# Kernel tuning notes

Measured on AMD Instinct MI355X. Metric: run time of the kernel, lower is better.

The kernel has to match this reference:

```python
"""Hybrid diffusion / flow-matching backbone: DEPTH layers of a trunk with parallel head groups.

Each layer: adaLN-modulated sandwich RMSNorm around (a) a token-mixing sub-layer whose mixing width
is split between a multi-scale pooling mixer (PoolFormer style, 4 channel groups, windows 2/4/8/16,
centred, cumulative-sum form) and 2-D neighbourhood attention over the latent grid (NATTEN style,
min(8,ROWS) x 16 clamped window, learned 2-D relative position bias, plus all context keys in the same
softmax), concatenated into one output projection; and (b) a squared-ReLU MLP. Context tokens are an
un-noised prefix sharing all layer weights, modulated by c_ctx, and read only context tokens.

Inputs: x (BATCH, SEQ, D_MODEL), c (BATCH, D_MODEL), ctx (BATCH, CTX_LEN, D_MODEL), c_ctx (D_MODEL,),
plus per-layer parameters stacked on a leading DEPTH axis. Output: latent stream (BATCH, SEQ, D_MODEL).
"""
import jax, jax.numpy as jnp
from jax import lax
import numpy as np

D_MODEL = 1024
BATCH = 8
SEQ = 4096
DEPTH = 4

GRID_W = 64
CTX_LEN = 256
MIX_WIDTH = D_MODEL
POOL_WIDTH = MIX_WIDTH // 2
N_POOL_GROUPS = 4
POOL_GROUP_DIM = POOL_WIDTH // N_POOL_GROUPS
POOL_WINDOWS = (2, 4, 8, 16)
ATTN_WIDTH = MIX_WIDTH - POOL_WIDTH
N_HEADS = 8
HEAD_DIM = ATTN_WIDTH // N_HEADS
NA_KH = 8
NA_KW = 16
NA_QB = 16
NA_KB = 32
NA_NCB = GRID_W // NA_QB
D_FF = 4 * D_MODEL
N_MOD = 6
EPS = 1e-6


def _rmsnorm(x, g):
    x32 = x.astype(jnp.float32)
    y = x32 * lax.rsqrt(jnp.mean(x32 * x32, axis=-1, keepdims=True) + EPS)
    return (y * g.astype(jnp.float32)).astype(x.dtype)


def _modulate(x, gain, shift, scale):
    return _rmsnorm(x, gain) * (1 + scale) + shift


def _project(h, w_in_l):
    p = h @ w_in_l
    B, L, _ = p.shape
    u = p[..., :POOL_WIDTH]
    q, k, v = jnp.split(p[..., POOL_WIDTH:], 3, axis=-1)
    shp = (B, L, N_HEADS, HEAD_DIM)
    return u, q.reshape(shp), k.reshape(shp), v.reshape(shp)


def _pool_mixer(u, pool_w, pool_scale):
    B, L, _ = u.shape
    u32 = u.reshape(B, L, N_POOL_GROUPS, POOL_GROUP_DIM).astype(jnp.float32)
    cs = jnp.concatenate([jnp.zeros_like(u32[:, :1]), jnp.cumsum(u32, axis=1)], axis=1)
    t = jnp.arange(L)
    diffs = []
    for g, w in enumerate(POOL_WINDOWS):
        lo = w // 2
        hi = w - 1 - lo
        start = jnp.clip(t - lo, 0, L)
        end = jnp.clip(t + hi + 1, 0, L)
        count = (end - start).astype(jnp.float32)[None, :, None]
        diffs.append((cs[:, end, g] - cs[:, start, g]) / count - u32[:, :, g])
    d = jnp.stack(diffs, axis=2).astype(u.dtype)
    y = jnp.einsum('blgc,gcd->blgd', d, pool_w)
    return y.reshape(B, L, POOL_WIDTH) * pool_scale


def _na_column_tables():
    qcol = np.arange(GRID_W).reshape(NA_NCB, NA_QB)
    q_start = np.clip(qcol - NA_KW // 2, 0, GRID_W - NA_KW)
    kc0 = np.clip(np.arange(NA_NCB) * NA_QB - NA_KW // 2, 0, GRID_W - NA_KB)
    col_idx = kc0[:, None] + np.arange(NA_KB)
    kc = col_idx[:, None, :]
    mask = (kc >= q_start[:, :, None]) & (kc < q_start[:, :, None] + NA_KW)
    dc = np.clip(kc - qcol[:, :, None] + NA_KW - 1, 0, 2 * NA_KW - 2)
    return col_idx.astype(np.int32), mask, dc.astype(np.int32)


def _neighbourhood_attention(q, k, v, k_ctx, v_ctx, rpb):
    B, L, H, Dh = q.shape
    rows = L // GRID_W
    kh = min(NA_KH, rows)
    col_np, mask_np, dc_np = _na_column_tables()
    col_idx = jnp.asarray(col_np)
    col_mask = jnp.asarray(mask_np)[:, :, None, :]
    dc_idx = jnp.asarray(dc_np)[:, :, None, :]
    qg = q.reshape(B, rows, GRID_W, H, Dh)
    kg = k.reshape(B, rows, GRID_W, H, Dh)
    vg = v.reshape(B, rows, GRID_W, H, Dh)
    scale = Dh ** -0.5
    n_loc = kh * NA_KB

    def row_block(r):
        rs = jnp.clip(r - kh // 2, 0, rows - kh)
        q_r = lax.dynamic_index_in_dim(qg, r, axis=1, keepdims=False).reshape(B, NA_NCB, NA_QB, H, Dh)
        k_b = lax.dynamic_slice_in_dim(kg, rs, kh, axis=1)[:, :, col_idx]
        v_b = lax.dynamic_slice_in_dim(vg, rs, kh, axis=1)[:, :, col_idx]
        s_loc = jnp.einsum('bnqhd,brnkhd->bhnqrk', q_r, k_b).astype(jnp.float32) * scale
        dr_idx = rs + jnp.arange(kh) - r + (NA_KH - 1)
        bias = rpb[:, dr_idx[None, None, :, None], dc_idx]
        s_loc = jnp.where(col_mask, s_loc + bias.astype(jnp.float32), -jnp.inf)
        s_ctx = jnp.einsum('bnqhd,bkhd->bhnqk', q_r, k_ctx).astype(jnp.float32) * scale
        s = jnp.concatenate([s_loc.reshape(B, H, NA_NCB, NA_QB, n_loc), s_ctx], axis=-1)
        p = jax.nn.softmax(s, axis=-1).astype(v.dtype)
        p_loc = p[..., :n_loc].reshape(B, H, NA_NCB, NA_QB, kh, NA_KB)
        p_ctx = p[..., n_loc:]
        o = (jnp.einsum('bhnqrk,brnkhd->bnqhd', p_loc, v_b)
             + jnp.einsum('bhnqk,bkhd->bnqhd', p_ctx, v_ctx))
        return o.reshape(B, GRID_W, H, Dh)

    out = lax.map(row_block, jnp.arange(rows))
    return jnp.moveaxis(out, 0, 1).reshape(B, L, H * Dh)


def _context_attention(q, k, v):
    B, C, H, Dh = q.shape
    s = jnp.einsum('bqhd,bkhd->bhqk', q, k).astype(jnp.float32) * (Dh ** -0.5)
    p = jax.nn.softmax(s, axis=-1).astype(v.dtype)
    return jnp.einsum('bhqk,bkhd->bqhd', p, v).reshape(B, C, H * Dh)


def _sq_relu_mlp(h, w1, w2):
    return jnp.square(jax.nn.relu(h @ w1)) @ w2


def setup_inputs(seed: int = 0) -> dict:
    key = jax.random.key(seed)
    ks = jax.random.split(key, 17)
    D = D_MODEL
    nrm = jax.random.normal
    return {
        'x': nrm(ks[0], (BATCH, SEQ, D), jnp.float32),
        'c': nrm(ks[1], (BATCH, D), jnp.float32),
        'ctx': nrm(ks[2], (BATCH, CTX_LEN, D), jnp.float32),
        'c_ctx': nrm(ks[3], (D,), jnp.float32),
        'w_mod': nrm(ks[4], (DEPTH, D, N_MOD * D), jnp.float32) * (0.5 * D ** -0.5),
        'b_mod': nrm(ks[5], (DEPTH, N_MOD * D), jnp.float32) * 0.02,
        'g_pre_mix': 1.0 + 0.1 * nrm(ks[6], (DEPTH, D), jnp.float32),
        'g_post_mix': 1.0 + 0.1 * nrm(ks[7], (DEPTH, D), jnp.float32),
        'g_pre_mlp': 1.0 + 0.1 * nrm(ks[8], (DEPTH, D), jnp.float32),
        'g_post_mlp': 1.0 + 0.1 * nrm(ks[9], (DEPTH, D), jnp.float32),
        'w_in': nrm(ks[10], (DEPTH, D, POOL_WIDTH + 3 * ATTN_WIDTH), jnp.float32) * D ** -0.5,
        'pool_w': nrm(ks[11], (DEPTH, N_POOL_GROUPS, POOL_GROUP_DIM, POOL_GROUP_DIM), jnp.float32) * POOL_GROUP_DIM ** -0.5,
        'pool_scale': 1.0 + 0.1 * nrm(ks[12], (DEPTH, POOL_WIDTH), jnp.float32),
        'rpb': 0.1 * nrm(ks[13], (DEPTH, N_HEADS, 2 * NA_KH - 1, 2 * NA_KW - 1), jnp.float32),
        'w_out': nrm(ks[14], (DEPTH, MIX_WIDTH, D), jnp.float32) * MIX_WIDTH ** -0.5,
        'w_mlp_in': nrm(ks[15], (DEPTH, D, D_FF), jnp.float32) * D ** -0.5,
        'w_mlp_out': nrm(ks[16], (DEPTH, D_FF, D), jnp.float32) * D_FF ** -0.5,
    }


def reference(x, c, ctx, c_ctx, w_mod, b_mod, g_pre_mix, g_post_mix, g_pre_mlp, g_post_mlp,
              w_in, pool_w, pool_scale, rpb, w_out, w_mlp_in, w_mlp_out):
    for l in range(DEPTH):
        last = l == DEPTH - 1
        mod_x = (jax.nn.silu(c) @ w_mod[l] + b_mod[l])[:, None, :]
        mod_c = jax.nn.silu(c_ctx) @ w_mod[l] + b_mod[l]
        sh1, sc1, gt1, sh2, sc2, gt2 = jnp.split(mod_x, N_MOD, axis=-1)
        csh1, csc1, cgt1, csh2, csc2, cgt2 = jnp.split(mod_c, N_MOD, axis=-1)

        h_x = _modulate(x, g_pre_mix[l], sh1, sc1)
        h_c = _modulate(ctx, g_pre_mix[l], csh1, csc1)
        u_x, q_x, k_x, v_x = _project(h_x, w_in[l])
        u_c, q_c, k_c, v_c = _project(h_c, w_in[l])
        attn_x = _neighbourhood_attention(q_x, k_x, v_x, k_c, v_c, rpb[l])
        mix_x = jnp.concatenate([_pool_mixer(u_x, pool_w[l], pool_scale[l]), attn_x], axis=-1) @ w_out[l]
        x = x + gt1 * _rmsnorm(mix_x, g_post_mix[l])
        y_x = _sq_relu_mlp(_modulate(x, g_pre_mlp[l], sh2, sc2), w_mlp_in[l], w_mlp_out[l])
        x = x + gt2 * _rmsnorm(y_x, g_post_mlp[l])

        if not last:
            attn_c = _context_attention(q_c, k_c, v_c)
            mix_c = jnp.concatenate([_pool_mixer(u_c, pool_w[l], pool_scale[l]), attn_c], axis=-1) @ w_out[l]
            ctx = ctx + cgt1 * _rmsnorm(mix_c, g_post_mix[l])
            y_c = _sq_relu_mlp(_modulate(ctx, g_pre_mlp[l], csh2, csc2), w_mlp_in[l], w_mlp_out[l])
            ctx = ctx + cgt2 * _rmsnorm(y_c, g_post_mlp[l])
    return x
```

## Files before the change

kernel.hip:

```cpp
#include <hip/hip_runtime.h>
#include <hip/hip_cooperative_groups.h>
#include <cstdio>
#include <cstdint>
namespace cg = cooperative_groups;

#ifndef MK_SPLIT
#define MK_SPLIT 0
#endif

#ifndef PROBE_DUP
#define PROBE_DUP 0
#endif
#define LAS __attribute__((address_space(3)))
typedef unsigned short bf16_t;
typedef short bf16x8 __attribute__((ext_vector_type(8)));
typedef float f32x4 __attribute__((ext_vector_type(4)));
typedef float f32x2 __attribute__((ext_vector_type(2)));
typedef unsigned u32x4 __attribute__((ext_vector_type(4)));
typedef unsigned u32x2 __attribute__((ext_vector_type(2)));

constexpr int DM = 1024, NB = 8, SEQ = 4096, CT = 256, DEPTH = 4, FF = 4096, NIN = 2048;
constexpr int ML = NB * SEQ, MC = NB * CT, MT = ML + MC;
constexpr int NMOD = 6 * DM;
constexpr int VTP = MT + 128;
constexpr int PBW = 1536;
constexpr float EPS = 1e-6f;
constexpr int NWAVES = 8, NTHR = 512;

constexpr size_t MiB = 1u << 20;
constexpr size_t WS_MOD = 0;
constexpr size_t WS_SS = 1 * MiB;
constexpr size_t WS_BAR = 3 * MiB + 512 * 1024;
constexpr size_t WS_CTXR = 4 * MiB;
constexpr size_t WS_WIN = 12 * MiB;
constexpr size_t WS_WOUT = 28 * MiB;
constexpr size_t WS_W1 = 36 * MiB;
constexpr size_t WS_W2 = 68 * MiB;
constexpr size_t WS_XN = 100 * MiB;
constexpr size_t WS_H = 168 * MiB;
constexpr size_t WS_PB = WS_H;
constexpr size_t WS_VT = 270 * MiB;
constexpr size_t WS_MIX = 306 * MiB;
constexpr size_t WS_XR = 440 * MiB;
constexpr size_t WS_END = 504 * MiB;
static_assert(WS_PB + (size_t)MT * PBW * 2 <= WS_VT && WS_VT + (size_t)512 * VTP * 2 <= WS_MIX && WS_MIX + (size_t)MT * DM * 2 <= WS_END, "ws");
static_assert(WS_H + (size_t)MT * FF * 2 <= WS_XR && WS_XR + (size_t)ML * DM * 2 <= WS_END && (size_t)8 * MC * DM * 4 <= (size_t)ML * DM * 4, "ws h");

constexpr int LDS_BYTES = 163840;

typedef __bf16 bf16v2 __attribute__((ext_vector_type(2)));
__device__ __forceinline__ unsigned cvt_pk_bf16(float lo, float hi) { const f32x2 v = (f32x2){lo, hi}; return __builtin_bit_cast(unsigned, __builtin_convertvector(v, bf16v2)); }
__device__ __forceinline__ float bf_lo(unsigned w) { return __uint_as_float(w << 16); }
__device__ __forceinline__ float bf_hi(unsigned w) { return __uint_as_float(w & 0xffff0000u); }
template <int CTRL> __device__ __forceinline__ float dpp_f(float v) { return __builtin_bit_cast(float, __builtin_amdgcn_update_dpp(0, __builtin_bit_cast(int, v), CTRL, 0xf, 0xf, false)); }
__device__ __forceinline__ float wave_sum(float v) {
    v += dpp_f<0xB1>(v); v += dpp_f<0x4E>(v); v += dpp_f<0x141>(v); v += dpp_f<0x140>(v);
    v += __shfl_xor(v, 16); v += __shfl_xor(v, 32);
    return v;
}
#define LDS_WAIT() asm volatile("s_waitcnt lgkmcnt(0)" ::: "memory")

namespace pg8 {
constexpr int BM = 256, BK = 64, HALF = 128, HTB = HALF * BK * 2, STAGE_BYTES = 8 * HTB, NXCD = 8, WGM = 8;
__host__ __device__ __forceinline__ int lds_byte(int r, int c) { const int st = (r >> 4) * 2 + (c >> 5), rr = r & 15, cc = c & 31, ob = rr * 64 + cc * 2; return st * 1024 + (ob ^ (((ob >> 9) & 1) << 5)); }
__host__ __device__ __forceinline__ void stage_rc(int b, int& R, int& C) { const int st = b / 1024, sb = b % 1024, swz = sb ^ (((sb >> 9) & 1) << 5); R = (st >> 1) * 16 + swz / 64; C = (st & 1) * 32 + (swz % 64) / 2; }
__host__ __device__ __forceinline__ int perm32(int rho) { const int n = rho >> 4, i = rho & 15; return 8 * (i >> 2) + 4 * n + (i & 3); }

struct Unit { int pm, pn, ks; };
constexpr int KSPLIT = 8;
struct Gemm { const bf16_t* A; const bf16_t* Bt; int K; int nN_main; };

struct StaticOrder {
    int nM, nN, nwg, G, c, nsplit;
    __device__ __forceinline__ void init(int nM_, int nN_, int G_, int c_, int nsplit_ = 0) { nM = nM_; nN = nN_; nwg = nM * nN; G = G_; c = c_; nsplit = nsplit_; }
    __device__ __forceinline__ bool next(int i, Unit& u) const {
        const long L = (long)i * G + c; if (L >= nwg + nsplit * nN * KSPLIT) return false;
        int pm, pn, ks;
        if (L >= nwg) { const int e = (int)L - nwg, cu = e / KSPLIT; ks = e % KSPLIT; pm = nM + cu / nN; pn = cu % nN; }
        else {
            int wgid = (int)L; { const int q = nwg / NXCD, r = nwg % NXCD, xcd = wgid % NXCD, off = wgid / NXCD; wgid = (xcd < r ? xcd * (q + 1) : r * (q + 1) + (xcd - r) * q) + off; }
            const int nig = WGM * nN, gid = wgid / nig, fm = gid * WGM, gsz = (nM - fm) < WGM ? (nM - fm) : WGM;
            pm = fm + ((wgid % nig) % gsz); pn = (wgid % nig) / gsz; ks = -1;
        }
        u.pm = pm; u.pn = pn; u.ks = ks; return true;
    }
};

template <int MODE> struct Epi {
    bf16_t* O; bf16_t* O2; float* part;
    __device__ __forceinline__ void operator()(const f32x4 (&acc)[2][2][4][2], const Unit& u, int wr, int wc, int fr, int fq) const {
        int prow = u.pm, pcol = u.pn; bf16_t* base = O; size_t ldc = (MODE == 0) ? PBW : (MODE == 1 ? DM : FF);
        if (MODE == 0 && u.pn >= 6) { prow = u.pn - 6; pcol = u.pm; base = O2; ldc = VTP; }
        const int row0 = prow * BM + wr * 64 + fr, col0 = pcol * BM + wc * 32 + 8 * fq;
        if (MODE == 1 && u.ks >= 0) {
            float* pb = part + ((size_t)u.ks * MC + (size_t)(row0 - ML)) * DM + col0;
#pragma unroll
            for (int ai = 0; ai < 2; ++ai)
#pragma unroll
                for (int m = 0; m < 4; ++m) { float* rowp = pb + (size_t)(ai * HALF + m * 16) * DM;
#pragma unroll
                    for (int bj = 0; bj < 2; ++bj) { *(f32x4*)(rowp + bj * HALF) = acc[ai][bj][m][0]; *(f32x4*)(rowp + bj * HALF + 4) = acc[ai][bj][m][1]; } }
            return;
        }
#pragma unroll
        for (int ai = 0; ai < 2; ++ai)
#pragma unroll
            for (int m = 0; m < 4; ++m) { bf16_t* rowp = base + (size_t)(row0 + ai * HALF + m * 16) * ldc + col0;
#pragma unroll
                for (int bj = 0; bj < 2; ++bj) { f32x4 v0 = acc[ai][bj][m][0], v1 = acc[ai][bj][m][1];
                    if (MODE == 2) {
#pragma unroll
                        for (int e = 0; e < 4; ++e) { const float a = fmaxf(v0[e], 0.f), b = fmaxf(v1[e], 0.f); v0[e] = a * a; v1[e] = b * b; } }
                    u32x4 w; w.x = cvt_pk_bf16(v0[0], v0[1]); w.y = cvt_pk_bf16(v0[2], v0[3]); w.z = cvt_pk_bf16(v1[0], v1[1]); w.w = cvt_pk_bf16(v1[2], v1[3]);
                    *(u32x4*)(rowp + bj * HALF) = w; } }
    }
};

template <class EpiT, bool ALIGN_EPI>
__device__ __forceinline__ void gemm_phase(LAS unsigned char* lds, const Gemm g, const StaticOrder& S, const EpiT& E, const int tid) {
    const int wid = __builtin_amdgcn_readfirstlane(tid >> 6), lane = tid & 63, wr = wid >> 2, wc = wid & 3, fr = lane & 15, fq = lane >> 4;
    const int K = g.K;
    unsigned voffA[2], voffB[2];
#pragma unroll
    for (int i = 0; i < 2; ++i) { int R, C; stage_rc(tid * 16 + i * 8192, R, C); const int Rb = (R & ~31) + perm32(R & 31);
        voffA[i] = (unsigned)(R * K + C) * 2u; voffB[i] = (unsigned)(Rb * K + C) * 2u; }
    const size_t kstep = (size_t)(BK * 2);
    const size_t hstep = (size_t)HALF * K * 2;
    const size_t tstep = 2 * hstep;
    const unsigned ldsw = (unsigned)wid * 1024u;
    const int aoff = lds_byte(wr * 64 + fr, fq * 8), boff = lds_byte(wc * 32 + fr, fq * 8);
#define PG8_SA(b, h) (((b) * 2 + (h)) * HTB)
#define PG8_SB(b, h) ((4 + (b) * 2 + (h)) * HTB)
#define PG8_STAGE(bufoff, gbase, voff) do { _Pragma("unroll") for (int _i = 0; _i < 2; ++_i) \
        __builtin_amdgcn_global_load_lds((const unsigned*)((const char*)(gbase) + (voff)[_i]), (LAS unsigned*)(lds + (bufoff) + ldsw + _i * 8192), 16, 0, 0); } while (0)
#define PG8_LDA(dst, b, h) do { _Pragma("unroll") for (int m = 0; m < 4; ++m) _Pragma("unroll") for (int k = 0; k < 2; ++k) dst[m][k] = *(const LAS bf16x8*)(lds + PG8_SA(b, h) + aoff + m * 2048 + k * 1024); } while (0)
#define PG8_LDB(dst, b, h) do { _Pragma("unroll") for (int n = 0; n < 2; ++n) _Pragma("unroll") for (int k = 0; k < 2; ++k) dst[n][k] = *(const LAS bf16x8*)(lds + PG8_SB(b, h) + boff + n * 2048 + k * 1024); } while (0)
// ... 13 lines not shown
    for (int a = 0; a < 2; ++a)
#pragma unroll
        for (int b = 0; b < 2; ++b)
#pragma unroll
            for (int m = 0; m < 4; ++m)
#pragma unroll
                for (int n = 0; n < 2; ++n) acc[a][b][m][n] = (f32x4){0.f, 0.f, 0.f, 0.f};
    bf16x8 At[4][2], B0[2][2], B1[2][2];
    const char* cA; const char* cB; PG8_PTRS(cur, cA, cB);
    PG8_STAGE(PG8_SB(0, 0), cB, voffB); PG8_STAGE(PG8_SB(0, 1), cB + hstep, voffB); PG8_STAGE(PG8_SA(0, 0), cA, voffA); PG8_STAGE(PG8_SA(0, 1), cA + hstep, voffA);
    if (wr == 1) PG8_BAR;
    PG8_WAIT_V(2); PG8_BAR;
    PG8_STAGE(PG8_SB(1, 0), cB + kstep, voffB); PG8_STAGE(PG8_SA(1, 0), cA + kstep, voffA); PG8_STAGE(PG8_SB(1, 1), cB + hstep + kstep, voffB);
    PG8_WAIT_V(6); PG8_BAR;
    for (;;) {
        const bool has_next = S.next(ui + 1, nxt);
        const char* nA = cA; const char* nB = cB; if (has_next) PG8_PTRS(nxt, nA, nB);
        const int nt = (cur.ks >= 0) ? (K / KSPLIT) / BK : K / BK;
        for (int t = 0; t < nt; t += 2) {
            const bool last = (t == nt - 2);
            const char* a1 = cA + (size_t)(t + 1) * kstep;
            const char* a2 = last ? nA : cA + (size_t)(t + 2) * kstep; const char* b2 = last ? nB : cB + (size_t)(t + 2) * kstep;
            const char* a3 = a2 + kstep; const char* b3 = b2 + kstep;
            PG8_LDB(B0, 0, 0); PG8_LDB(B1, 0, 1); PG8_SCHED; PG8_LDA(At, 0, 0); PG8_STAGE(PG8_SA(1, 1), a1 + hstep, voffA);
            PG8_WAIT_V(8); PG8_WAIT_L(0); PG8_BAR; PG8_MMA(0, 0, At, B0); PG8_MMA(0, 1, At, B1); PG8_BAR; PG8_SCHED;
            PG8_LDA(At, 0, 1); PG8_STAGE(PG8_SB(0, 0), b2, voffB); PG8_STAGE(PG8_SB(0, 1), b2 + hstep, voffB); PG8_STAGE(PG8_SA(0, 0), a2, voffA);
            PG8_WAIT_V(8); PG8_WAIT_L(0); PG8_BAR; PG8_MMA(1, 0, At, B0); PG8_MMA(1, 1, At, B1); PG8_BAR; PG8_SCHED;
            PG8_LDB(B0, 1, 0); PG8_LDB(B1, 1, 1); PG8_SCHED; PG8_LDA(At, 1, 0); PG8_STAGE(PG8_SA(0, 1), a2 + hstep, voffA);
            PG8_WAIT_V(8); PG8_WAIT_L(0); PG8_BAR; PG8_MMA(0, 0, At, B0); PG8_MMA(0, 1, At, B1); PG8_BAR; PG8_SCHED;
            PG8_LDA(At, 1, 1); PG8_STAGE(PG8_SB(1, 0), b3, voffB); PG8_STAGE(PG8_SB(1, 1), b3 + hstep, voffB); PG8_STAGE(PG8_SA(1, 0), a3, voffA);
            PG8_WAIT_V(8); PG8_WAIT_L(0); PG8_BAR; PG8_MMA(1, 0, At, B0); PG8_MMA(1, 1, At, B1); PG8_BAR; PG8_SCHED;
        }
        if constexpr (ALIGN_EPI) { if (wr == 0) PG8_BAR; }
        E(acc, cur, wr, wc, fr, fq);
        if (!has_next) break;
#pragma unroll
        for (int a = 0; a < 2; ++a)
#pragma unroll
            for (int b = 0; b < 2; ++b)
#pragma unroll
                for (int m = 0; m < 4; ++m)
#pragma unroll
                    for (int n = 0; n < 2; ++n) acc[a][b][m][n] = (f32x4){0.f, 0.f, 0.f, 0.f};
        cur = nxt; cA = nA; cB = nB; ++ui;
        if constexpr (ALIGN_EPI) { if (wr == 1) PG8_BAR; }
    }
    PG8_WAIT_V(0);
    if constexpr (!ALIGN_EPI) { if (wr == 0) PG8_BAR; }
    PG8_BAR;
#undef PG8_SA
#undef PG8_SB
#undef PG8_STAGE
#undef PG8_LDA
#undef PG8_LDB
#undef PG8_MMA
#undef PG8_WAIT_V
#undef PG8_WAIT_L
#undef PG8_BAR
#undef PG8_SCHED
#undef PG8_PTRS
}
}

#define XB_TMO      128
#define XB_XCNT(j)  (256  + 64 * (j))
#define XB_XSUB(j)  (1280 + 64 * (j))
#define XB_XGEN(j)  (2304 + 64 * (j))
// ... 124 lines not shown
#pragma unroll 4
    for (int d = 0; d < 128; ++d) { const float w = wo[d * 64 + n];
#pragma unroll
        for (int c = 0; c < 16; ++c) acc[c] += pw[(cb + c) * 129 + d] * w; }
    bf16_t* dst = (bf16_t*)(p.ws + WS_WOUT) + (size_t)l * DM * DM + (size_t)(n0 + n) * DM + g * 128 + cb;
    u32x4 o0, o1;
    o0.x = cvt_pk_bf16(acc[0], acc[1]); o0.y = cvt_pk_bf16(acc[2], acc[3]); o0.z = cvt_pk_bf16(acc[4], acc[5]); o0.w = cvt_pk_bf16(acc[6], acc[7]);
    o1.x = cvt_pk_bf16(acc[8], acc[9]); o1.y = cvt_pk_bf16(acc[10], acc[11]); o1.z = cvt_pk_bf16(acc[12], acc[13]); o1.w = cvt_pk_bf16(acc[14], acc[15]);
    *(u32x4*)dst = o0; *(u32x4*)(dst + 8) = o1;
    __syncthreads();
}

__device__ __forceinline__ void phase_prologue(const Params& p, LAS unsigned char* lds, int G, int tid, int wave, int lane) {
    for (int it = blockIdx.x; it < DEPTH * 24; it += G) mod_item(p, lds, it, tid, wave, lane);
    for (int it = blockIdx.x; it < DEPTH * 64; it += G) weff_item(p, lds, it, tid, wave, lane);
    LAS float* scr = (LAS float*)(lds + wave * 16384);
    const int gw = blockIdx.x * NWAVES + wave, NGW = G * NWAVES;
    constexpr int I_IN = 16 * 64, I_O = 8 * 32, I_1 = 16 * 128, I_2 = 64 * 32, I_L = I_IN + I_O + I_1 + I_2;
    for (int it = gw; it < DEPTH * I_L; it += NGW) {
        const int l = it / I_L; int r = it % I_L;
        if (r < I_IN) { transpose_item(p.in[I_WIN] + (size_t)l * DM * NIN, NIN, (bf16_t*)(p.ws + WS_WIN) + (size_t)l * NIN * DM, DM, 0, NIN / 32, scr, r, lane); continue; } r -= I_IN;
        if (r < I_O) { transpose_item(p.in[I_WOUT] + (size_t)l * DM * DM + (size_t)512 * DM, DM, (bf16_t*)(p.ws + WS_WOUT) + (size_t)l * DM * DM, DM, 512, DM / 32, scr, r, lane); continue; } r -= I_O;
        if (r < I_1) { transpose_item(p.in[I_W1] + (size_t)l * DM * FF, FF, (bf16_t*)(p.ws + WS_W1) + (size_t)l * FF * DM, DM, 0, FF / 32, scr, r, lane); continue; } r -= I_1;
        transpose_item(p.in[I_W2] + (size_t)l * FF * DM, DM, (bf16_t*)(p.ws + WS_W2) + (size_t)l * DM * FF, FF, 0, DM / 32, scr, r, lane);
    }
}

struct RowArgs {
    const void* xlat; const void* xctx; bool xin_f32;
    void* olat; void* octx; bool xout_f32;
    const float* gpost; const float* mod_cur;
    int gate_off;
    const float* gpre; const float* mod_nxt; int sh_off, sc_off;
    int nrows; bool has_y, write_xn, ctx_split;
};
__device__ __forceinline__ f32x4 bfx4_lo(u32x4 w) { return (f32x4){bf_lo(w.x), bf_hi(w.x), bf_lo(w.y), bf_hi(w.y)}; }
__device__ __forceinline__ f32x4 bfx4_hi(u32x4 w) { return (f32x4){bf_lo(w.z), bf_hi(w.z), bf_lo(w.w), bf_hi(w.w)}; }
__device__ __forceinline__ void phase_rows(const Params& p, const RowArgs& a, int G, int wave, int lane) {
    bf16_t* XN = (bf16_t*)(p.ws + WS_XN);
    const int gw = blockIdx.x * NWAVES + wave, NGW = G * NWAVES;
    f32x4 gpo[4], gpr[4];
#pragma unroll
    for (int j = 0; j < 4; ++j) { const int c = 8 * lane + 512 * (j >> 1) + 4 * (j & 1);
        gpo[j] = a.has_y ? *(const f32x4*)(a.gpost + c) : (f32x4){0.f, 0.f, 0.f, 0.f};
        gpr[j] = a.write_xn ? *(const f32x4*)(a.gpre + c) : (f32x4){0.f, 0.f, 0.f, 0.f}; }
    const int wpb = NGW / NB;
    const bool bmaj = (NGW % NB == 0) && ((SEQ / 2) % wpb == 0);
    const int ppw = bmaj ? (SEQ / 2) / wpb : 0;
    const int nit = bmaj ? ppw + ((a.nrows > ML) ? ((a.nrows - ML) / 2 + NGW - 1) / NGW : 0) : (a.nrows / 2 + NGW - 1) / NGW;
    int cur_rb = -1;
    f32x4 gt[4], sh[4], sc[4];
#pragma unroll 1
    for (int it = 0; it < nit; ++it) {
        int mp;
        if (bmaj) mp = (it < ppw) ? (gw / wpb) * (SEQ / 2) + (gw % wpb) + it * wpb : ML / 2 + gw + (it - ppw) * NGW;
        else mp = gw + it * NGW;
        if (mp >= a.nrows / 2) break;
        const int m0 = 2 * mp; const bool isl = m0 < ML; const int rb = isl ? (m0 >> 12) : 8;
        const size_t xoff = isl ? (size_t)m0 * DM : (size_t)(m0 - ML) * DM;
        const void* xrb = isl ? a.xlat : a.xctx; void* xob = isl ? a.olat : a.octx;
        bf16_t* xn = XN + (size_t)m0 * DM;
        const size_t moff = (size_t)rb * NMOD;
        f32x4 v[2][4], y[2][4];
        if (a.xin_f32) {
#pragma unroll
            for (int u = 0; u < 2; ++u)
#pragma unroll
                for (int j = 0; j < 4; ++j) v[u][j] = *(const f32x4*)((const float*)xrb + xoff + u * DM + 8 * lane + 512 * (j >> 1) + 4 * (j & 1));
        } else {
#pragma unroll
            for (int u = 0; u < 2; ++u)
#pragma unroll
                for (int jb = 0; jb < 2; ++jb) { const u32x4 xw = *(const u32x4*)((const bf16_t*)xrb + xoff + u * DM + 8 * lane + 512 * jb); v[u][2 * jb] = bfx4_lo(xw); v[u][2 * jb + 1] = bfx4_hi(xw); }
        }
        if (a.has_y) {
            if (isl || !a.ctx_split) {
#pragma unroll
                for (int u = 0; u < 2; ++u)
#pragma unroll
                    for (int jb = 0; jb < 2; ++jb) { const u32x4 yw = *(const u32x4*)(xn + u * DM + 8 * lane + 512 * jb); y[u][2 * jb] = bfx4_lo(yw); y[u][2 * jb + 1] = bfx4_hi(yw); }
            } else {
                const float* part = (const float*)p.out;
#pragma unroll
                for (int u = 0; u < 2; ++u)
#pragma unroll
                    for (int j = 0; j < 4; ++j) { const float* pp = part + (size_t)(m0 + u - ML) * DM + 8 * lane + 512 * (j >> 1) + 4 * (j & 1); f32x4 s = *(const f32x4*)pp;
#pragma unroll
                        for (int k = 1; k < pg8::KSPLIT; ++k) s += *(const f32x4*)(pp + (size_t)k * MC * DM);
                        y[u][j] = s; }
            }
        }
        if (rb != cur_rb) {
            cur_rb = rb;
            if (a.has_y) {
#pragma unroll
                for (int j = 0; j < 4; ++j) gt[j] = *(const f32x4*)(a.mod_cur + moff + a.gate_off + 8 * lane + 512 * (j >> 1) + 4 * (j & 1));
            }
            if (a.write_xn) {
#pragma unroll
                for (int j = 0; j < 4; ++j) { const int c = 8 * lane + 512 * (j >> 1) + 4 * (j & 1); sh[j] = *(const f32x4*)(a.mod_nxt + moff + a.sh_off + c); sc[j] = *(const f32x4*)(a.mod_nxt + moff + a.sc_off + c); }
            }
        }
        __builtin_amdgcn_sched_barrier(0);
        if (a.has_y) {
#pragma unroll
            for (int u = 0; u < 2; ++u) {
                float s = 0.f;
#pragma unroll
                for (int j = 0; j < 4; ++j) s += (y[u][j][0] * y[u][j][0] + y[u][j][1] * y[u][j][1]) + (y[u][j][2] * y[u][j][2] + y[u][j][3] * y[u][j][3]);
                const float rstd = rsqrtf(wave_sum(s) * (1.f / DM) + EPS);
#pragma unroll
                for (int j = 0; j < 4; ++j) v[u][j] = v[u][j] + gt[j] * (y[u][j] * rstd * gpo[j]);
                if (a.xout_f32) {
#pragma unroll
                    for (int j = 0; j < 4; ++j) *(f32x4*)((float*)xob + xoff + u * DM + 8 * lane + 512 * (j >> 1) + 4 * (j & 1)) = v[u][j];
                } else {
#pragma unroll
                    for (int jb = 0; jb < 2; ++jb) { u32x4 w; w.x = cvt_pk_bf16(v[u][2 * jb][0], v[u][2 * jb][1]); w.y = cvt_pk_bf16(v[u][2 * jb][2], v[u][2 * jb][3]);
                        w.z = cvt_pk_bf16(v[u][2 * jb + 1][0], v[u][2 * jb + 1][1]); w.w = cvt_pk_bf16(v[u][2 * jb + 1][2], v[u][2 * jb + 1][3]);
                        *(u32x4*)((bf16_t*)xob + xoff + u * DM + 8 * lane + 512 * jb) = w; v[u][2 * jb] = bfx4_lo(w); v[u][2 * jb + 1] = bfx4_hi(w); }
                } }
        }
        if (a.write_xn) {
#pragma unroll
            for (int u = 0; u < 2; ++u) {
                float s2 = 0.f;
#pragma unroll
                for (int j = 0; j < 4; ++j) s2 += (v[u][j][0] * v[u][j][0] + v[u][j][1] * v[u][j][1]) + (v[u][j][2] * v[u][j][2] + v[u][j][3] * v[u][j][3]);
                const float rstd = rsqrtf(wave_sum(s2) * (1.f / DM) + EPS);
#pragma unroll
                for (int jb = 0; jb < 2; ++jb) { const f32x4 h0 = (v[u][2 * jb] * rstd * gpr[2 * jb]) * (sc[2 * jb] + 1.f) + sh[2 * jb], h1 = (v[u][2 * jb + 1] * rstd * gpr[2 * jb + 1]) * (sc[2 * jb + 1] + 1.f) + sh[2 * jb + 1];
                    u32x4 w; w.x = cvt_pk_bf16(h0[0], h0[1]); w.y = cvt_pk_bf16(h0[2], h0[3]); w.z = cvt_pk_bf16(h1[0], h1[1]); w.w = cvt_pk_bf16(h1[2], h1[3]);
                    *(u32x4*)(xn + u * DM + 8 * lane + 512 * jb) = w; } }
        }
    }
}

// ... 165 lines not shown
    }
    __syncthreads();
}

constexpr int NPHASE = 2 + 7 * DEPTH;
__global__ void __launch_bounds__(NTHR) fwd_kernel(Params p) {
    extern __shared__ __attribute__((aligned(16))) unsigned char lds_raw[];
    LAS unsigned char* lds = (LAS unsigned char*)lds_raw;
    const int G = gridDim.x;
    const int ph_hi = p.ph_hi;
    volatile LAS unsigned* xst = (volatile LAS unsigned*)(lds + LDS_BYTES - 16);
    if (threadIdx.x < 4) xst[threadIdx.x] = 0u;
    unsigned* const xbar = (unsigned*)(p.ws + WS_BAR);
    if (blockIdx.x == 0) for (int i = threadIdx.x; i < XCD_BAR_WORDS; i += NTHR) __hip_atomic_store(&xbar[i], 0u, __ATOMIC_RELAXED, __HIP_MEMORY_SCOPE_AGENT);
    __syncthreads();
    XcdBarrier xb; xb.bar = xbar; xb.x = 0; xb.st = xst;
    bool xb_posted = false;
    for (int ph = p.ph_lo; ph < ph_hi; ++ph) {
#if PROBE_DUP
        int ptype = -1; if (ph == 0) ptype = 0; else if (ph >= 2) { const int s_ = (ph - 2) % 7; ptype = (s_ == 0) ? 2 : (s_ == 1) ? 1 : (s_ == 2) ? 3 : (s_ == 4) ? 4 : (s_ == 5) ? 5 : -1; }
        const int nrep = (ptype >= 0 && ((PROBE_DUP >> ptype) & 1)) ? 2 : 1;
        for (int rep = 0; rep < nrep; ++rep) {
        if (rep) __syncthreads();
#endif
        int z = 0; asm volatile("s_mov_b32 %0, 0" : "=s"(z));
        Params q;
#pragma unroll
        for (int i = 0; i < 17; ++i) q.in[i] = p.in[i] + z;
        q.out = p.out + z; q.ws = p.ws + z; q.ph_lo = 0; q.ph_hi = 0;
        const int tid = threadIdx.x + z, lane = tid & 63, wave = __builtin_amdgcn_readfirstlane(tid >> 6);
        const float* mod = (const float*)(q.ws + WS_MOD);
        bf16_t* XN = (bf16_t*)(q.ws + WS_XN);
        bf16_t* ctxr = (bf16_t*)(q.ws + WS_CTXR); bf16_t* xres = (bf16_t*)(q.ws + WS_XR);
        if (ph == 0) phase_prologue(q, lds, G, tid, wave, lane);
        else if (ph == 1) {
            RowArgs a{}; a.xlat = q.in[I_X]; a.xctx = q.in[I_CTX]; a.xin_f32 = true; a.nrows = MT; a.has_y = false; a.write_xn = true;
            a.gpre = q.in[I_GPREMIX]; a.mod_nxt = mod; a.sh_off = 0; a.sc_off = DM;
            phase_rows(q, a, G, wave, lane);
        } else {
            const int l = (ph - 2) / 7, s = (ph - 2) % 7; const bool last = (l == DEPTH - 1);
            const int nMrows = last ? ML / 256 : MT / 256;
            if (s == 0) {
                pg8::Gemm g{XN, (const bf16_t*)(q.ws + WS_WIN) + (size_t)l * NIN * DM, DM, 6};
                pg8::StaticOrder S; S.init(MT / 256, 8, G, (int)blockIdx.x);
                pg8::Epi<0> E{(bf16_t*)(q.ws + WS_PB), (bf16_t*)(q.ws + WS_VT), nullptr};
                pg8::gemm_phase<pg8::Epi<0>, true>(lds, g, S, E, tid);
            } else if (s == 1) {
                phase_mixer(q, lds, l, !last, G, tid, wave, lane, 1 + ((PROBE_DUP >> 8) & 1), 1 + ((PROBE_DUP >> 6) & 1));
            } else if (s == 2) {
                pg8::Gemm g{(const bf16_t*)(q.ws + WS_MIX), (const bf16_t*)(q.ws + WS_WOUT) + (size_t)l * DM * DM, DM, 1 << 30};
                pg8::StaticOrder S; S.init(ML / 256, 4, G, (int)blockIdx.x, last ? 0 : MC / 256);
                pg8::Epi<1> E{XN, nullptr, q.out};
                pg8::gemm_phase<pg8::Epi<1>, true>(lds, g, S, E, tid);
            } else if (s == 3) {
                RowArgs a{}; a.xlat = (l == 0) ? (const void*)q.in[I_X] : (const void*)xres; a.xctx = (l == 0) ? (const void*)q.in[I_CTX] : (const void*)ctxr; a.xin_f32 = (l == 0); a.olat = xres; a.octx = ctxr; a.xout_f32 = false;
                a.gpost = q.in[I_GPOSTMIX] + l * DM; a.mod_cur = mod + (size_t)l * 9 * NMOD; a.gate_off = 2 * DM;
                a.gpre = q.in[I_GPREMLP] + l * DM; a.mod_nxt = a.mod_cur; a.sh_off = 3 * DM; a.sc_off = 4 * DM;
                a.nrows = nMrows * 256; a.has_y = true; a.write_xn = true; a.ctx_split = true;
                phase_rows(q, a, G, wave, lane);
            } else if (s == 4) {
                pg8::Gemm g{XN, (const bf16_t*)(q.ws + WS_W1) + (size_t)l * FF * DM, DM, 1 << 30};
                pg8::StaticOrder S; S.init(nMrows, 16, G, (int)blockIdx.x);
                pg8::Epi<2> E{(bf16_t*)(q.ws + WS_H), nullptr, nullptr};
                pg8::gemm_phase<pg8::Epi<2>, true>(lds, g, S, E, tid);
            } else if (s == 5) {
                pg8::Gemm g{(const bf16_t*)(q.ws + WS_H), (const bf16_t*)(q.ws + WS_W2) + (size_t)l * DM * FF, FF, 1 << 30};
                pg8::StaticOrder S; S.init(ML / 256, 4, G, (int)blockIdx.x, last ? 0 : MC / 256);
                pg8::Epi<1> E{XN, nullptr, q.out};
                pg8::gemm_phase<pg8::Epi<1>, true>(lds, g, S, E, tid);
            } else {
                RowArgs a{}; a.xlat = xres; a.xctx = ctxr; a.xin_f32 = false; a.olat = last ? (void*)q.out : (void*)xres; a.octx = ctxr; a.xout_f32 = last;
                a.gpost = q.in[I_GPOSTMLP] + l * DM; a.mod_cur = mod + (size_t)l * 9 * NMOD; a.gate_off = 5 * DM;
                a.nrows = nMrows * 256; a.has_y = true; a.write_xn = !last; a.ctx_split = true;
                if (!last) { a.gpre = q.in[I_GPREMIX] + (l + 1) * DM; a.mod_nxt = mod + (size_t)(l + 1) * 9 * NMOD; a.sh_off = 0; a.sc_off = DM; }
                phase_rows(q, a, G, wave, lane);
            }
        }
#if PROBE_DUP
        }
#endif
        if (ph + 1 < ph_hi) {
            if (!xb_posted) { cg::this_grid().sync(); xb = xcd_barrier_post(xbar, xst); xb_posted = true; }
            else { xcd_barrier(xb); if (PROBE_DUP & 128) xcd_barrier(xb); }
        }
    }
}

extern "C" void kernel_launch(void* const* d_in, const int* in_sizes, int n_in, void* d_out, int out_size, void* d_ws, size_t ws_size, hipStream_t stream) {
    static int grid = 0;
    if (grid == 0) {
        if (n_in != 17 || in_sizes[0] != ML * DM || out_size != ML * DM || ws_size < WS_END) { fprintf(stderr, "kernel_launch: unexpected shapes (n_in %d, in0 %d, out %d, ws %zu)\n", n_in, n_in > 0 ? in_sizes[0] : -1, out_size, ws_size); grid = -1; return; }
        int dev = 0, cus = 0, per_cu = 0;
        (void)hipGetDevice(&dev);
        (void)hipDeviceGetAttribute(&cus, hipDeviceAttributeMultiprocessorCount, dev);
        if (hipFuncSetAttribute((const void*)fwd_kernel, hipFuncAttributeMaxDynamicSharedMemorySize, LDS_BYTES) != hipSuccess) { fprintf(stderr, "kernel_launch: hipFuncSetAttribute failed\n"); grid = -1; return; }
        if (hipOccupancyMaxActiveBlocksPerMultiprocessor(&per_cu, (const void*)fwd_kernel, NTHR, LDS_BYTES) != hipSuccess || per_cu < 1) { fprintf(stderr, "kernel_launch: occupancy query says %d\n", per_cu); per_cu = 1; }
        (void)hipGetLastError();
        grid = cus * 1;
    }
    if (grid < 0) return;
    Params p{};
    for (int i = 0; i < 17; ++i) p.in[i] = (const float*)d_in[i];
    p.out = (float*)d_out; p.ws = (unsigned char*)d_ws;
#if MK_SPLIT
    for (int ph = 0; ph < NPHASE; ++ph) { p.ph_lo = ph; p.ph_hi = ph + 1; hipLaunchKernelGGL(fwd_kernel, dim3(grid), dim3(NTHR), LDS_BYTES, stream, p); }
#else
    p.ph_lo = 0; p.ph_hi = NPHASE;
    void* args[] = {&p};
// ... 5 lines not shown
```

Baseline: 4.135 ms.

## Fuse post-RMSNorm gated residual into out-projection GEMM epilogues

The W_out and MLP-down GEMM epilogues for latent rows now compute the per-row RMS across the four column panels. Each panel writes partial sums to global slots and spins on an atomic counter until all four have arrived. The epilogue then applies the gated residual directly into the bf16 residual stream, or the f32 output on the last layer, so the following row phases only process context rows and pre-norm. This removes an M x D round trip through global memory and part of the row-phase work. In exchange it adds inter-workgroup spin-waits inside the GEMM that can stall or deadlock if panels of one row block are not co-resident, plus a counter reset in the prologue and an extra residual copy in the first row phase.

Result: no change. 4.111 ms (-0.6%).

```diff
diff --git a/kernel.hip b/kernel.hip
--- a/kernel.hip
+++ b/kernel.hip
@@ -29,7 +29,9 @@
 
 constexpr size_t MiB = 1u << 20;
 constexpr size_t WS_MOD = 0;
-constexpr size_t WS_SS = 1 * MiB;
+constexpr size_t WS_CNT = 1 * MiB;
+constexpr size_t WS_SLOT1 = 1 * MiB + 512 * 1024, WS_SLOT2 = 2 * MiB;
+constexpr int CNT_BANK = 128 * 64;
 constexpr size_t WS_BAR = 3 * MiB + 512 * 1024;
 constexpr size_t WS_CTXR = 4 * MiB;
 constexpr size_t WS_WIN = 12 * MiB;
@@ -59,6 +61,9 @@
     return v;
 }
 #define LDS_WAIT() asm volatile("s_waitcnt lgkmcnt(0)" ::: "memory")
+__device__ __forceinline__ f32x4 bfx4_lo(u32x4 w) { return (f32x4){bf_lo(w.x), bf_hi(w.x), bf_lo(w.y), bf_hi(w.y)}; }
+__device__ __forceinline__ f32x4 bfx4_hi(u32x4 w) { return (f32x4){bf_lo(w.z), bf_hi(w.z), bf_lo(w.w), bf_hi(w.w)}; }
+
 
 namespace pg8 {
 constexpr int BM = 256, BK = 64, HALF = 128, HTB = HALF * BK * 2, STAGE_BYTES = 8 * HTB, NXCD = 8, WGM = 8;
@@ -86,9 +91,73 @@
     }
 };
 
+struct FuseArgs {
+    unsigned char* ws; float* xoutf;
+    const float* modl; const float* modn;
+    const float* gpost; const float* gpre;
+    int gate_off, sh_off, sc_off, cbank, write_xn, out_f32;
+};
+__device__ __forceinline__ void panel_rms(const f32x4 (&v)[2][2][4][2], int pm, int pn, int wr, int wc, int fr, int fq, LAS unsigned char* xl, int wid, int lane, float* slots, unsigned* cnt) {
+    LAS float* P = (LAS float*)xl;
+    LAS float* S = (LAS float*)(xl + 4096);
+#pragma unroll
+    for (int ai = 0; ai < 2; ++ai)
+#pragma unroll
+        for (int m = 0; m < 4; ++m) { float q = 0.f;
+#pragma unroll
+            for (int bj = 0; bj < 2; ++bj)
+#pragma unroll
+                for (int n = 0; n < 2; ++n) { const f32x4 x = v[ai][bj][m][n]; q += (x[0] * x[0] + x[1] * x[1]) + (x[2] * x[2] + x[3] * x[3]); }
+            q += __shfl_xor(q, 16); q += __shfl_xor(q, 32);
+            if (fq == 0) P[(ai * HALF + wr * 64 + m * 16 + fr) * 4 + wc] = q; }
+    asm volatile("s_waitcnt lgkmcnt(0)" ::: "memory"); __builtin_amdgcn_s_barrier(); asm volatile("" ::: "memory");
+    const int row = wid * 32 + (lane & 31);
+    unsigned* sl = (unsigned*)slots + (size_t)(pm * BM + row) * 4;
+    if (lane < 32) { const float f = (P[row * 4 + 0] + P[row * 4 + 1]) + (P[row * 4 + 2] + P[row * 4 + 3]);
+        __hip_atomic_store(sl + pn, __float_as_uint(f), __ATOMIC_RELAXED, __HIP_MEMORY_SCOPE_AGENT); }
+    asm volatile("s_waitcnt vmcnt(0)" ::: "memory");
+    if (lane == 0) __hip_atomic_fetch_add(cnt + 64 * pm, 1u, __ATOMIC_RELAXED, __HIP_MEMORY_SCOPE_AGENT);
+    if (wid == 0) {
+        unsigned sp = 0;
+        while ((unsigned)__builtin_amdgcn_readfirstlane((int)__hip_atomic_load(cnt + 64 * pm, __ATOMIC_RELAXED, __HIP_MEMORY_SCOPE_AGENT)) < 32u) { __builtin_amdgcn_s_sleep(2); if (++sp > (1u << 21)) break; }
+        __builtin_amdgcn_fence(__ATOMIC_ACQUIRE, "agent");
+    }
+    asm volatile("s_waitcnt vmcnt(0) lgkmcnt(0)" ::: "memory"); __builtin_amdgcn_s_barrier(); asm volatile("" ::: "memory");
+    if (lane < 32) { float s = 0.f;
+#pragma unroll
+        for (int t = 0; t < 4; ++t) s += __uint_as_float(__hip_atomic_load(sl + t, __ATOMIC_RELAXED, __HIP_MEMORY_SCOPE_AGENT));
+        S[row] = rsqrtf(s * (1.f / DM) + EPS); }
+    asm volatile("s_waitcnt vmcnt(0) lgkmcnt(0)" ::: "memory"); __builtin_amdgcn_s_barrier(); asm volatile("" ::: "memory");
+}
+__device__ __forceinline__ void fused_epi(f32x4 (&acc)[2][2][4][2], const Unit& u, int wr, int wc, int fr, int fq, LAS unsigned char* xl, int wid, int lane, const FuseArgs& f) {
+    const int pm = u.pm, pn = u.pn; const size_t mrow = (size_t)(pm >> 4) * NMOD;
+    const int colb = pn * BM + wc * 32 + 8 * fq;
+    const LAS float* S = (const LAS float*)(xl + 4096);
+    panel_rms(acc, pm, pn, wr, wc, fr, fq, xl, wid, lane, (float*)(f.ws + WS_SLOT1), (unsigned*)(f.ws + WS_CNT) + f.cbank * CNT_BANK);
+    {
+        f32x4 Gv[2][2];
+#pragma unroll
+        for (int bj = 0; bj < 2; ++bj)
+#pragma unroll
+            for (int n = 0; n < 2; ++n) { const int c = colb + bj * HALF + 4 * n; Gv[bj][n] = *(const f32x4*)(f.modl + f.gate_off + mrow + c) * *(const f32x4*)(f.gpost + c); }
+#pragma unroll
+        for (int ai = 0; ai < 2; ++ai)
+#pragma unroll
+            for (int m = 0; m < 4; ++m) { const int r = ai * HALF + wr * 64 + m * 16 + fr; const float rstd = S[r];
+#pragma unroll
+                for (int bj = 0; bj < 2; ++bj) { const size_t off = (size_t)(pm * BM + r) * DM + colb + bj * HALF;
+                    const u32x4 xw = *(const u32x4*)((const bf16_t*)(f.ws + WS_XR) + off);
+                    const f32x4 x0 = bfx4_lo(xw) + Gv[bj][0] * (acc[ai][bj][m][0] * rstd), x1 = bfx4_hi(xw) + Gv[bj][1] * (acc[ai][bj][m][1] * rstd);
+                    if (f.out_f32) { *(f32x4*)(f.xoutf + off) = x0; *(f32x4*)(f.xoutf + off + 4) = x1; acc[ai][bj][m][0] = x0; acc[ai][bj][m][1] = x1; }
+                    else { u32x4 w; w.x = cvt_pk_bf16(x0[0], x0[1]); w.y = cvt_pk_bf16(x0[2], x0[3]); w.z = cvt_pk_bf16(x1[0], x1[1]); w.w = cvt_pk_bf16(x1[2], x1[3]);
+                        *(u32x4*)((bf16_t*)(f.ws + WS_XR) + off) = w; acc[ai][bj][m][0] = bfx4_lo(w); acc[ai][bj][m][1] = bfx4_hi(w); } }
+                __builtin_amdgcn_sched_barrier(0); }
+    }
+}
+
 template <int MODE> struct Epi {
-    bf16_t* O; bf16_t* O2; float* part;
-    __device__ __forceinline__ void operator()(const f32x4 (&acc)[2][2][4][2], const Unit& u, int wr, int wc, int fr, int fq) const {
+    bf16_t* O; bf16_t* O2; float* part; FuseArgs f;
+    __device__ __forceinline__ void operator()(f32x4 (&acc)[2][2][4][2], const Unit& u, int wr, int wc, int fr, int fq, LAS unsigned char* xl, int wid, int lane) const {
         int prow = u.pm, pcol = u.pn; bf16_t* base = O; size_t ldc = (MODE == 0) ? PBW : (MODE == 1 ? DM : FF);
         if (MODE == 0 && u.pn >= 6) { prow = u.pn - 6; pcol = u.pm; base = O2; ldc = VTP; }
         const int row0 = prow * BM + wr * 64 + fr, col0 = pcol * BM + wc * 32 + 8 * fq;
@@ -102,6 +171,7 @@
                     for (int bj = 0; bj < 2; ++bj) { *(f32x4*)(rowp + bj * HALF) = acc[ai][bj][m][0]; *(f32x4*)(rowp + bj * HALF + 4) = acc[ai][bj][m][1]; } }
             return;
         }
+        if (MODE == 1) { fused_epi(acc, u, wr, wc, fr, fq, xl, wid, lane, f); return; }
 #pragma unroll
         for (int ai = 0; ai < 2; ++ai)
 #pragma unroll
@@ -181,7 +251,7 @@
             PG8_WAIT_V(8); PG8_WAIT_L(0); PG8_BAR; PG8_MMA(1, 0, At, B0); PG8_MMA(1, 1, At, B1); PG8_BAR; PG8_SCHED;
         }
         if constexpr (ALIGN_EPI) { if (wr == 0) PG8_BAR; }
-        E(acc, cur, wr, wc, fr, fq);
+        E(acc, cur, wr, wc, fr, fq, lds + STAGE_BYTES, wid, lane);
         if (!has_next) break;
 #pragma unroll
         for (int a = 0; a < 2; ++a)
@@ -372,10 +442,8 @@
     const float* gpost; const float* mod_cur;
     int gate_off;
     const float* gpre; const float* mod_nxt; int sh_off, sc_off;
-    int nrows; bool has_y, write_xn, ctx_split;
+    int nrows; bool has_y, write_xn, ctx_split, ctx_only, copy_x, lat_no_y;
 };
-__device__ __forceinline__ f32x4 bfx4_lo(u32x4 w) { return (f32x4){bf_lo(w.x), bf_hi(w.x), bf_lo(w.y), bf_hi(w.y)}; }
-__device__ __forceinline__ f32x4 bfx4_hi(u32x4 w) { return (f32x4){bf_lo(w.z), bf_hi(w.z), bf_lo(w.w), bf_hi(w.w)}; }
 __device__ __forceinline__ void phase_rows(const Params& p, const RowArgs& a, int G, int wave, int lane) {
     bf16_t* XN = (bf16_t*)(p.ws + WS_XN);
     const int gw = blockIdx.x * NWAVES + wave, NGW = G * NWAVES;
@@ -391,12 +459,13 @@
     int cur_rb = -1;
     f32x4 gt[4], sh[4], sc[4];
 #pragma unroll 1
-    for (int it = 0; it < nit; ++it) {
+    for (int it = (a.ctx_only && bmaj) ? ppw : 0; it < nit; ++it) {
         int mp;
         if (bmaj) mp = (it < ppw) ? (gw / wpb) * (SEQ / 2) + (gw % wpb) + it * wpb : ML / 2 + gw + (it - ppw) * NGW;
-        else mp = gw + it * NGW;
+        else mp = ((a.ctx_only && !bmaj) ? ML / 2 : 0) + gw + it * NGW;
         if (mp >= a.nrows / 2) break;
         const int m0 = 2 * mp; const bool isl = m0 < ML; const int rb = isl ? (m0 >> 12) : 8;
+        const bool use_y = a.has_y && !(a.lat_no_y && isl);
         const size_t xoff = isl ? (size_t)m0 * DM : (size_t)(m0 - ML) * DM;
         const void* xrb = isl ? a.xlat : a.xctx; void* xob = isl ? a.olat : a.octx;
         bf16_t* xn = XN + (size_t)m0 * DM;
@@ -413,7 +482,7 @@
 #pragma unroll
                 for (int jb = 0; jb < 2; ++jb) { const u32x4 xw = *(const u32x4*)((const bf16_t*)xrb + xoff + u * DM + 8 * lane + 512 * jb); v[u][2 * jb] = bfx4_lo(xw); v[u][2 * jb + 1] = bfx4_hi(xw); }
         }
-        if (a.has_y) {
+        if (use_y) {
             if (isl || !a.ctx_split) {
 #pragma unroll
                 for (int u = 0; u < 2; ++u)
@@ -432,7 +501,7 @@
         }
         if (rb != cur_rb) {
             cur_rb = rb;
-            if (a.has_y) {
+            if (use_y) {
 #pragma unroll
                 for (int j = 0; j < 4; ++j) gt[j] = *(const f32x4*)(a.mod_cur + moff + a.gate_off + 8 * lane + 512 * (j >> 1) + 4 * (j & 1));
             }
@@ -442,7 +511,15 @@
             }
         }
         __builtin_amdgcn_sched_barrier(0);
-        if (a.has_y) {
+        if (a.copy_x) {
+#pragma unroll
+            for (int u = 0; u < 2; ++u)
+#pragma unroll
+                for (int jb = 0; jb < 2; ++jb) { u32x4 w; w.x = cvt_pk_bf16(v[u][2 * jb][0], v[u][2 * jb][1]); w.y = cvt_pk_bf16(v[u][2 * jb][2], v[u][2 * jb][3]);
+                    w.z = cvt_pk_bf16(v[u][2 * jb + 1][0], v[u][2 * jb + 1][1]); w.w = cvt_pk_bf16(v[u][2 * jb + 1][2], v[u][2 * jb + 1][3]);
+                    *(u32x4*)((bf16_t*)xob + xoff + u * DM + 8 * lane + 512 * jb) = w; v[u][2 * jb] = bfx4_lo(w); v[u][2 * jb + 1] = bfx4_hi(w); }
+        }
+        if (use_y) {
 #pragma unroll
             for (int u = 0; u < 2; ++u) {
                 float s = 0.f;
@@ -674,9 +751,12 @@
         const float* mod = (const float*)(q.ws + WS_MOD);
         bf16_t* XN = (bf16_t*)(q.ws + WS_XN);
         bf16_t* ctxr = (bf16_t*)(q.ws + WS_CTXR); bf16_t* xres = (bf16_t*)(q.ws + WS_XR);
-        if (ph == 0) phase_prologue(q, lds, G, tid, wave, lane);
+        if (ph == 0) {
+            for (int i = blockIdx.x * NTHR + tid; i < 16 * CNT_BANK; i += G * NTHR) __hip_atomic_store((unsigned*)(q.ws + WS_CNT) + i, 0u, __ATOMIC_RELAXED, __HIP_MEMORY_SCOPE_AGENT);
+            phase_prologue(q, lds, G, tid, wave, lane);
+        }
         else if (ph == 1) {
-            RowArgs a{}; a.xlat = q.in[I_X]; a.xctx = q.in[I_CTX]; a.xin_f32 = true; a.nrows = MT; a.has_y = false; a.write_xn = true;
+            RowArgs a{}; a.xlat = q.in[I_X]; a.xctx = q.in[I_CTX]; a.xin_f32 = true; a.nrows = MT; a.has_y = false; a.write_xn = true; a.copy_x = true; a.olat = xres; a.octx = ctxr;
             a.gpre = q.in[I_GPREMIX]; a.mod_nxt = mod; a.sh_off = 0; a.sc_off = DM;
             phase_rows(q, a, G, wave, lane);
         } else {
@@ -692,13 +772,15 @@
             } else if (s == 2) {
                 pg8::Gemm g{(const bf16_t*)(q.ws + WS_MIX), (const bf16_t*)(q.ws + WS_WOUT) + (size_t)l * DM * DM, DM, 1 << 30};
                 pg8::StaticOrder S; S.init(ML / 256, 4, G, (int)blockIdx.x, last ? 0 : MC / 256);
-                pg8::Epi<1> E{XN, nullptr, q.out};
+                pg8::FuseArgs fa{}; fa.ws = q.ws; fa.modl = mod + (size_t)l * 9 * NMOD; fa.modn = fa.modl; fa.gpost = q.in[I_GPOSTMIX] + l * DM; fa.gpre = q.in[I_GPREMLP] + l * DM;
+                fa.gate_off = 2 * DM; fa.sh_off = 3 * DM; fa.sc_off = 4 * DM; fa.cbank = l * 4; fa.write_xn = 1; fa.out_f32 = 0;
+                pg8::Epi<1> E{XN, nullptr, q.out, fa};
                 pg8::gemm_phase<pg8::Epi<1>, true>(lds, g, S, E, tid);
             } else if (s == 3) {
-                RowArgs a{}; a.xlat = (l == 0) ? (const void*)q.in[I_X] : (const void*)xres; a.xctx = (l == 0) ? (const void*)q.in[I_CTX] : (const void*)ctxr; a.xin_f32 = (l == 0); a.olat = xres; a.octx = ctxr; a.xout_f32 = false;
+                RowArgs a{}; a.xlat = xres; a.xctx = ctxr; a.xin_f32 = false; a.olat = xres; a.octx = ctxr; a.xout_f32 = false;
                 a.gpost = q.in[I_GPOSTMIX] + l * DM; a.mod_cur = mod + (size_t)l * 9 * NMOD; a.gate_off = 2 * DM;
                 a.gpre = q.in[I_GPREMLP] + l * DM; a.mod_nxt = a.mod_cur; a.sh_off = 3 * DM; a.sc_off = 4 * DM;
-                a.nrows = nMrows * 256; a.has_y = true; a.write_xn = true; a.ctx_split = true;
+                a.nrows = nMrows * 256; a.has_y = true; a.write_xn = true; a.ctx_split = true; a.lat_no_y = true;
                 phase_rows(q, a, G, wave, lane);
             } else if (s == 4) {
                 pg8::Gemm g{XN, (const bf16_t*)(q.ws + WS_W1) + (size_t)l * FF * DM, DM, 1 << 30};
@@ -708,14 +790,17 @@
             } else if (s == 5) {
                 pg8::Gemm g{(const bf16_t*)(q.ws + WS_H), (const bf16_t*)(q.ws + WS_W2) + (size_t)l * DM * FF, FF, 1 << 30};
                 pg8::StaticOrder S; S.init(ML / 256, 4, G, (int)blockIdx.x, last ? 0 : MC / 256);
-                pg8::Epi<1> E{XN, nullptr, q.out};
+                pg8::FuseArgs fa{}; fa.ws = q.ws; fa.xoutf = q.out; fa.modl = mod + (size_t)l * 9 * NMOD; fa.modn = mod + (size_t)(last ? l : l + 1) * 9 * NMOD; fa.gpost = q.in[I_GPOSTMLP] + l * DM; fa.gpre = q.in[I_GPREMIX] + (last ? l : l + 1) * DM;
+                fa.gate_off = 5 * DM; fa.sh_off = 0; fa.sc_off = DM; fa.cbank = l * 4 + 2; fa.write_xn = last ? 0 : 1; fa.out_f32 = last ? 1 : 0;
+                pg8::Epi<1> E{XN, nullptr, q.out, fa};
                 pg8::gemm_phase<pg8::Epi<1>, true>(lds, g, S, E, tid);
             } else {
                 RowArgs a{}; a.xlat = xres; a.xctx = ctxr; a.xin_f32 = false; a.olat = last ? (void*)q.out : (void*)xres; a.octx = ctxr; a.xout_f32 = last;
                 a.gpost = q.in[I_GPOSTMLP] + l * DM; a.mod_cur = mod + (size_t)l * 9 * NMOD; a.gate_off = 5 * DM;
                 a.nrows = nMrows * 256; a.has_y = true; a.write_xn = !last; a.ctx_split = true;
                 if (!last) { a.gpre = q.in[I_GPREMIX] + (l + 1) * DM; a.mod_nxt = mod + (size_t)(l + 1) * 9 * NMOD; a.sh_off = 0; a.sc_off = DM; }
-                phase_rows(q, a, G, wave, lane);
+                a.lat_no_y = true;
+                if (!last) phase_rows(q, a, G, wave, lane);
             }
         }
 #if PROBE_DUP
```
